# Performance work log

Hardware: AMD Instinct MI355X
Metric: run time of the kernel (lower is better)

The kernel has to match this reference:

```python
import jax, jax.numpy as jnp
from jax import lax
import numpy as np

D_MODEL = 1024
BATCH = 16
SEQ = 2048
DEPTH = 2
DEC_BATCH = 32
DEC_SEQ = 64

CHUNK = 64
N_EVEN = (DEPTH + 1) // 2
N_ODD = DEPTH // 2
EPS = 1e-6
A_HEADS = 16
A_KV_HEADS = 4
A_HEAD_DIM = 64
A_GROUP = A_HEADS // A_KV_HEADS
A_WIDTH = A_HEADS * A_HEAD_DIM
WINDOW = 128
WIN_CHUNKS = -(-WINDOW // CHUNK)
WIN_ROWS = WIN_CHUNKS * CHUNK
B_HEADS = 4
B_DK = 128
B_DV = 256
B_WIDTH = B_HEADS * B_DV
B_LOWRANK = 16
B_GATE_NORM = 16.0
C_WIDTH = 1536
C_BLOCKS = 8
C_BLOCK = C_WIDTH // C_BLOCKS
CONV_W = 4
LRU_C = 8.0
MIX_EVEN = A_WIDTH + B_WIDTH
SPLIT_EVEN = (A_WIDTH, A_KV_HEADS * A_HEAD_DIM, A_KV_HEADS * A_HEAD_DIM,
              B_HEADS * B_DK, B_HEADS * B_DK, B_WIDTH, B_LOWRANK, MIX_EVEN)
IN_EVEN = sum(SPLIT_EVEN)
IN_ODD = 2 * C_WIDTH


def _rmsnorm(x, g):
    xf = x.astype(jnp.float32)
    y = xf * lax.rsqrt(jnp.mean(xf * xf, axis=-1, keepdims=True) + EPS) * g.astype(jnp.float32)
    return y.astype(x.dtype)


def _split(z, sizes):
    offs = [int(o) for o in np.cumsum(sizes)[:-1]]
    return jnp.split(z, offs, axis=-1)


def _alibi_slopes():
    return 2.0 ** (-8.0 * jnp.arange(1, A_HEADS + 1, dtype=jnp.float32) / A_HEADS)


def _band(t):
    b, tl = t.shape[:2]
    nc = tl // CHUNK
    tp = jnp.pad(t, ((0, 0), (WIN_ROWS, 0), (0, 0), (0, 0)))
    tp = tp.reshape(b, nc + WIN_CHUNKS, CHUNK, t.shape[2], t.shape[3])
    return jnp.concatenate([tp[:, w:w + nc] for w in range(WIN_CHUNKS + 1)], axis=2)


def _sink_alibi_attention(qb, kb, vb, key_ok, sinks):
    lq, lk = qb.shape[2], kb.shape[2]
    s = jnp.einsum('bnikgd,bnjkd->bnkgij', qb, kb).astype(jnp.float32) * (A_HEAD_DIM ** -0.5)
    dist = jnp.abs(WIN_ROWS + jnp.arange(lq)[:, None] - jnp.arange(lk)[None, :]).astype(jnp.float32)
    slopes = _alibi_slopes().reshape(A_KV_HEADS, A_GROUP)
    s = s - slopes[:, :, None, None] * dist
    s = jnp.where(key_ok[None, :, None, None, None, :], s, jnp.float32(-1e30))
    sk = jnp.broadcast_to(sinks.astype(jnp.float32).reshape(A_KV_HEADS, A_GROUP)[:, :, None, None],
                          s.shape[:-1] + (1,))
    p = jax.nn.softmax(jnp.concatenate([s, sk], axis=-1), axis=-1)[..., :-1]
    o = jnp.einsum('bnkgij,bnjkd->bnikgd', p.astype(vb.dtype), vb)
    return o


def _gla(q, k, v, g, s0, blk):
    b, tl, h, dk = q.shape
    dv = v.shape[-1]
    n = tl // blk
    q = q.astype(jnp.float32).reshape(b, n, blk, h, dk)
    k = k.astype(jnp.float32).reshape(b, n, blk, h, dk)
    v = v.astype(jnp.float32).reshape(b, n, blk, h, dv)
    G = jnp.cumsum(g.reshape(b, n, blk, h, dk), axis=2)
    g_last = G[:, :, -1]
    qg = q * jnp.exp(G)
    kg = k * jnp.exp(-G)
    a = jnp.einsum('bnihd,bnjhd->bnhij', qg, kg)
    a = jnp.where(jnp.tril(jnp.ones((blk, blk), bool)), a, 0.0)
    o = jnp.einsum('bnhij,bnjhe->bnihe', a, v)
    kd = k * jnp.exp(g_last[:, :, None] - G)
    ds = jnp.einsum('bnjhd,bnjhe->bnhde', kd, v)

    def step(S, inp):
        dec, d = inp
        return jnp.exp(dec)[..., None] * S + d, S

    s_fin, s_in = lax.scan(step, s0, (jnp.moveaxis(g_last, 1, 0), jnp.moveaxis(ds, 1, 0)))
    o = o + jnp.einsum('bnihd,bnhde->bnihe', qg, jnp.moveaxis(s_in, 0, 1))
    return o.reshape(b, tl, h, dv), s_fin


def _even_layer(x, past, norm_g, w_in, w_lr, b_lr, sinks, gla_g, w_out):
    b, tl, _ = x.shape
    h = _rmsnorm(x, norm_g)
    z = h @ w_in
    aq, ak, av, bq, bk, bv, blr, gate = _split(z, SPLIT_EVEN)
    aq = aq.reshape(b, tl, A_KV_HEADS, A_GROUP, A_HEAD_DIM)
    ak = ak.reshape(b, tl, A_KV_HEADS, A_HEAD_DIM)
    av = av.reshape(b, tl, A_KV_HEADS, A_HEAD_DIM)
    if past is None:
        nc = tl // CHUNK
        qb = aq.reshape(b, nc, CHUNK, A_KV_HEADS, A_GROUP, A_HEAD_DIM)
        kb, vb = _band(ak), _band(av)
        key_pos = (jnp.arange(nc)[:, None] - WIN_CHUNKS) * CHUNK + jnp.arange(WIN_ROWS + CHUNK)[None, :]
        key_ok = key_pos >= 0
        new_k, new_v = ak[:, -WIN_ROWS:], av[:, -WIN_ROWS:]
        s0 = jnp.zeros((b, B_HEADS, B_DK, B_DV), jnp.float32)
        blk = CHUNK
    else:
        ck, cv, s0 = past
        qb = aq[:, None]
        kb = jnp.concatenate([ck.astype(ak.dtype), ak], axis=1)[:, None]
        vb = jnp.concatenate([cv.astype(av.dtype), av], axis=1)[:, None]
        key_ok = jnp.ones((1, WIN_ROWS + tl), bool)
        new_k, new_v = ak, av
        blk = tl
    ao = _sink_alibi_attention(qb, kb, vb, key_ok, sinks).reshape(b, tl, A_WIDTH)
    glog = jax.nn.log_sigmoid((blr @ w_lr + b_lr).astype(jnp.float32)) / B_GATE_NORM
    bo, s_new = _gla(bq.reshape(b, tl, B_HEADS, B_DK) * (B_DK ** -0.5),
                     bk.reshape(b, tl, B_HEADS, B_DK),
                     bv.reshape(b, tl, B_HEADS, B_DV),
                     glog.reshape(b, tl, B_HEADS, B_DK),
                     s0.astype(jnp.float32), blk)
    bo = _rmsnorm(bo, gla_g).reshape(b, tl, B_WIDTH).astype(x.dtype)
    y = jnp.concatenate([ao.astype(x.dtype), bo], axis=-1) * jax.nn.silu(gate)
    return x + y @ w_out, new_k, new_v, s_new


def _blockdiag(u, w, bias):
    b, tl = u.shape[:2]
    y = jnp.einsum('btnc,ncd->btnd', u.reshape(b, tl, C_BLOCKS, C_BLOCK), w)
    return y.reshape(b, tl, C_WIDTH) + bias


def _lin_comb(l, r):
    a1, b1 = l
    a2, b2 = r
    return a1 * a2, a2 * b1 + b2


def _odd_layer(x, hist, h0, norm_g, w_in, conv_w, conv_b, w_ra, b_ra, w_ri, b_ri, lam, w_out):
    b, tl, _ = x.shape
    h = _rmsnorm(x, norm_g)
    xb, gate = _split(h @ w_in, (C_WIDTH, C_WIDTH))
    xp = jnp.concatenate([hist.astype(xb.dtype), xb], axis=1)
    u = sum(xp[:, j:j + tl] * conv_w[j] for j in range(CONV_W)) + conv_b
    new_conv = xp[:, -(CONV_W - 1):]
    rg = jax.nn.sigmoid(_blockdiag(u, w_ra, b_ra).astype(jnp.float32))
    ig = jax.nn.sigmoid(_blockdiag(u, w_ri, b_ri).astype(jnp.float32))
    log_a = -LRU_C * rg * jax.nn.softplus(-lam.astype(jnp.float32))
    a = jnp.exp(log_a)
    bterm = jnp.sqrt(-jnp.expm1(2.0 * log_a)) * ig * u.astype(jnp.float32)
    bterm = bterm.at[:, 0].add(a[:, 0] * h0.astype(jnp.float32))
    _, hs = lax.associative_scan(_lin_comb, (a, bterm), axis=1)
    y = hs.astype(x.dtype) * jax.nn.silu(gate)
    return x + y @ w_out, new_conv, hs[:, -1]


def setup_inputs(seed: int = 0) -> dict:
    key = jax.random.key(seed)
    ks = jax.random.split(key, 32)
    f32 = jnp.float32
    nrm = lambda k, s, sc: jax.random.normal(k, s, f32) * sc
    u = jax.random.uniform(ks[26], (N_ODD, C_WIDTH), f32, 0.9, 0.999) ** (1.0 / LRU_C)
    return {
        "x_prompt": nrm(ks[0], (BATCH, SEQ, D_MODEL), 1.0),
        "x_sample": nrm(ks[1], (DEC_BATCH, DEC_SEQ, D_MODEL), 1.0),
        "cache_swa_k": nrm(ks[2], (N_EVEN, DEC_BATCH, WIN_ROWS, A_KV_HEADS, A_HEAD_DIM), 1.0),
        "cache_swa_v": nrm(ks[3], (N_EVEN, DEC_BATCH, WIN_ROWS, A_KV_HEADS, A_HEAD_DIM), 1.0),
        "state_gla": nrm(ks[4], (N_EVEN, DEC_BATCH, B_HEADS, B_DK, B_DV), 1.0),
        "cache_conv": nrm(ks[5], (N_ODD, DEC_BATCH, CONV_W - 1, C_WIDTH), 1.0),
        "state_lru": nrm(ks[6], (N_ODD, DEC_BATCH, C_WIDTH), 1.0),
        "norm_even": 1.0 + nrm(ks[7], (N_EVEN, D_MODEL), 0.02),
        "w_in_even": nrm(ks[8], (N_EVEN, D_MODEL, IN_EVEN), D_MODEL ** -0.5),
        "w_gate_lr": nrm(ks[9], (N_EVEN, B_LOWRANK, B_HEADS * B_DK), B_LOWRANK ** -0.5),
        "b_gate_lr": nrm(ks[10], (N_EVEN, B_HEADS * B_DK), 0.1),
        "sinks": nrm(ks[11], (N_EVEN, A_HEADS), 0.5),
        "gla_norm": 1.0 + nrm(ks[12], (N_EVEN, B_DV), 0.02),
        "w_out_even": nrm(ks[13], (N_EVEN, MIX_EVEN, D_MODEL), MIX_EVEN ** -0.5),
        "norm_odd": 1.0 + nrm(ks[14], (N_ODD, D_MODEL), 0.02),
        "w_in_odd": nrm(ks[15], (N_ODD, D_MODEL, IN_ODD), D_MODEL ** -0.5),
        "conv_w": nrm(ks[16], (N_ODD, CONV_W, C_WIDTH), CONV_W ** -0.5),
        "conv_b": nrm(ks[17], (N_ODD, C_WIDTH), 0.02),
        "w_rg_a": nrm(ks[18], (N_ODD, C_BLOCKS, C_BLOCK, C_BLOCK), C_BLOCK ** -0.5),
        "b_rg_a": nrm(ks[19], (N_ODD, C_WIDTH), 0.02),
        "w_rg_i": nrm(ks[20], (N_ODD, C_BLOCKS, C_BLOCK, C_BLOCK), C_BLOCK ** -0.5),
        "b_rg_i": nrm(ks[21], (N_ODD, C_WIDTH), 0.02),
        "lru_lambda": jnp.log(u / (1.0 - u)),
        "w_out_odd": nrm(ks[22], (N_ODD, C_WIDTH, D_MODEL), C_WIDTH ** -0.5),
        "norm_final": 1.0 + nrm(ks[23], (D_MODEL,), 0.02),
    }


def reference(x_prompt, x_sample, cache_swa_k, cache_swa_v, state_gla, cache_conv, state_lru,
              norm_even, w_in_even, w_gate_lr, b_gate_lr, sinks, gla_norm, w_out_even,
              norm_odd, w_in_odd, conv_w, conv_b, w_rg_a, b_rg_a, w_rg_i, b_rg_i, lru_lambda,
              w_out_odd, norm_final):
    xp, xs = x_prompt, x_sample
    pk, pv, pg, pc, pl = [], [], [], [], []
    sk, sv, sg, sc, sl = [], [], [], [], []
    for layer in range(DEPTH):
        if layer % 2 == 0:
            e = layer // 2
            wts = (norm_even[e], w_in_even[e], w_gate_lr[e], b_gate_lr[e], sinks[e], gla_norm[e], w_out_even[e])
            xp, k_, v_, s_ = _even_layer(xp, None, *wts)
            pk.append(k_); pv.append(v_); pg.append(s_)
            xs, k_, v_, s_ = _even_layer(xs, (cache_swa_k[e], cache_swa_v[e], state_gla[e]), *wts)
            sk.append(k_); sv.append(v_); sg.append(s_)
        else:
            o = layer // 2
            wts = (norm_odd[o], w_in_odd[o], conv_w[o], conv_b[o], w_rg_a[o], b_rg_a[o],
                   w_rg_i[o], b_rg_i[o], lru_lambda[o], w_out_odd[o])
            hist0 = jnp.zeros((xp.shape[0], CONV_W - 1, C_WIDTH), xp.dtype)
            h00 = jnp.zeros((xp.shape[0], C_WIDTH), jnp.float32)
            xp, c_, l_ = _odd_layer(xp, hist0, h00, *wts)
            pc.append(c_); pl.append(l_)
            xs, c_, l_ = _odd_layer(xs, cache_conv[o], state_lru[o], *wts)
            sc.append(c_); sl.append(l_)
    y_prompt = _rmsnorm(xp, norm_final)
    y_sample = _rmsnorm(xs, norm_final)
    new_swa_k_prompt = jnp.stack(pk)
    new_swa_v_prompt = jnp.stack(pv)
    new_gla_prompt = jnp.stack(pg)
    new_conv_prompt = jnp.stack(pc)
    new_lru_prompt = jnp.stack(pl)
    new_swa_k_sample = jnp.stack(sk)
    new_swa_v_sample = jnp.stack(sv)
    new_gla_sample = jnp.stack(sg)
    new_conv_sample = jnp.stack(sc)
    new_lru_sample = jnp.stack(sl)
    return (y_prompt, y_sample, new_swa_k_prompt, new_swa_v_prompt, new_gla_prompt, new_conv_prompt,
            new_lru_prompt, new_swa_k_sample, new_swa_v_sample, new_gla_sample, new_conv_sample,
            new_lru_sample)
```

## Files before the change

### kernel.hip

```cpp
#include <hip/hip_runtime.h>
#include <hip/hip_cooperative_groups.h>
#include <cstdio>
namespace cg = cooperative_groups;

#ifndef ONE_LAUNCH
#define ONE_LAUNCH 1
#endif

#define LAS __attribute__((address_space(3)))
typedef unsigned short bf16_t;
typedef short bf16x8 __attribute__((ext_vector_type(8)));
typedef short bf16x4 __attribute__((ext_vector_type(4)));
typedef float f32x4 __attribute__((ext_vector_type(4)));
typedef unsigned u32x4 __attribute__((ext_vector_type(4)));
typedef unsigned u32x2 __attribute__((ext_vector_type(2)));

constexpr int T_P = 32768, T_S = 2048, T = T_P + T_S, DM = 1024;
constexpr int NE_PAD = 6144;
constexpr int LDS_BYTES = 159744;
constexpr int NTHR = 512;
constexpr float EPS = 1e-6f;

constexpr size_t WS_WINE = 0;
constexpr size_t WS_WOUTE = WS_WINE + (size_t)NE_PAD * 1024 * 2;
// ... 286 lines not shown
#pragma unroll
        for (int it = 0; it < 8; ++it) {
            if (it + 2 < 8) { if ((it + 2) % 3 == 0) EOB_LOAD(0, it + 2); else if ((it + 2) % 3 == 1) EOB_LOAD(1, it + 2); else EOB_LOAD(2, it + 2); }
            const int ai = it >> 2, m = it & 3;
            const int row = row0 + ai * 128 + m * 16;
            float ss = 0.f;
#pragma unroll
            for (int bj = 0; bj < 2; ++bj)
#pragma unroll
                for (int n = 0; n < 2; ++n) {
                    const int col = col0 + bj * 128 + n * 16;
                    const u32x2 rw = r[it % 3][bj * 2 + n];
                    f32x4 v = acc[ai][bj][m][n];
                    v[0] += bflo(rw.x); v[1] += bfhi(rw.x); v[2] += bflo(rw.y); v[3] += bfhi(rw.y);
                    u32x2 w; w.x = cvt_pk_bf16(v[0], v[1]); w.y = cvt_pk_bf16(v[2], v[3]);
                    *(u32x2*)(xb + (size_t)row * 1024 + col) = w;
                    ss += v[0] * v[0] + v[1] * v[1] + v[2] * v[2] + v[3] * v[3];
                }
            ss += __shfl_xor(ss, 16); ss += __shfl_xor(ss, 32);
            if (fq == 0) atomicAdd(rowsq + row, ss);
        }
#undef EOB_LOAD
    }
};

struct EpiInOdd {
    static constexpr bool PERM = true;
    bf16_t* z2; const float* rowsq;
    __device__ __forceinline__ void operator()(const AccT& acc, const pg8::Unit& u, int wr, int wc, int fr, int fq) const {
        const int row0 = u.pm * 256 + wr * 64 + fr, col0 = u.pn * 256 + wc * 32 + 8 * fq;
        float rsv[8];
#pragma unroll
        for (int it = 0; it < 8; ++it) rsv[it] = rowsq[row0 + (it >> 2) * 128 + (it & 3) * 16];
#pragma unroll
        for (int ai = 0; ai < 2; ++ai)
#pragma unroll
            for (int m = 0; m < 4; ++m) {
                const int row = row0 + ai * 128 + m * 16; const float rs = rsqrtf(rsv[ai * 4 + m] * (1.f / 1024.f) + EPS);
#pragma unroll
                for (int bj = 0; bj < 2; ++bj) {
                    const f32x4 v0 = acc[ai][bj][m][0] * rs, v1 = acc[ai][bj][m][1] * rs;
                    u32x4 w; w.x = cvt_pk_bf16(v0[0], v0[1]); w.y = cvt_pk_bf16(v0[2], v0[3]); w.z = cvt_pk_bf16(v1[0], v1[1]); w.w = cvt_pk_bf16(v1[2], v1[3]);
                    *(u32x4*)(z2 + (size_t)row * 3072 + col0 + bj * 128) = w;
                }
            }
    }
};

struct EpiPartial {
    static constexpr bool PERM = false;
    float* P;
    __device__ __forceinline__ void operator()(const AccT& acc, const pg8::Unit& u, int wr, int wc, int fr, int fq) const {
        float* base = P + (size_t)u.aux * 65536 + (size_t)(wr * 64 + fr) * 256 + wc * 32 + 4 * fq;
#pragma unroll
        for (int ai = 0; ai < 2; ++ai)
#pragma unroll
            for (int m = 0; m < 4; ++m)
#pragma unroll
                for (int bj = 0; bj < 2; ++bj)
#pragma unroll
                    for (int n = 0; n < 2; ++n) *(f32x4*)(base + (size_t)(ai * 128 + m * 16) * 256 + bj * 128 + n * 16) = acc[ai][bj][m][n];
    }
};
__device__ __forceinline__ void splitk_reduce(const pg8::StaticOrder& S, int first, int nsl, const float* P, bf16_t* xb, float* rowsq) {
    const int lane = threadIdx.x & 63;
    const int gw = (int)((blockIdx.x * NTHR + threadIdx.x) >> 6), nw = (int)((gridDim.x * NTHR) >> 6);
    for (int ri = gw; ri < 32 * 256; ri += nw) {
        const int ui = ri >> 8, r = ri & 255;
        pg8::Unit u; S.map(first + ui, u);
        const int row = u.pm * 256 + r, col = u.pn * 256 + lane * 4;
        const u32x2 rw = *(const u32x2*)(xb + (size_t)row * 1024 + col);
        f32x4 v = {bflo(rw.x), bfhi(rw.x), bflo(rw.y), bfhi(rw.y)};
        for (int sl = 0; sl < nsl; ++sl) v += *(const f32x4*)(P + ((size_t)(sl * 32 + ui) * 256 + r) * 256 + lane * 4);
        u32x2 w; w.x = cvt_pk_bf16(v[0], v[1]); w.y = cvt_pk_bf16(v[2], v[3]);
        *(u32x2*)(xb + (size_t)row * 1024 + col) = w;
        float ss = v[0] * v[0] + v[1] * v[1] + v[2] * v[2] + v[3] * v[3];
#pragma unroll
        for (int o = 32; o >= 1; o >>= 1) ss += __shfl_xor(ss, o);
        if (lane == 0) atomicAdd(rowsq + row, ss);
    }
}

template <int MODE>
__device__ __forceinline__ void transpose_w(const float* __restrict__ src, int K, int Nsrc, bf16_t* __restrict__ dst, int Ndst, const float* __restrict__ gain, long gtid, long gsz) {
    const long total = (long)(K / 8) * Ndst;
#pragma unroll 4
    for (long it = gtid; it < total; it += gsz) {
        const int n = (int)(it % Ndst), k8 = (int)(it / Ndst);
        int sc = n;
        if (MODE == 1) { if (n < 3584) sc = n; else sc = n + 16; }
        u32x4 w = {0u, 0u, 0u, 0u};
        if (sc >= 0) {
            const float* s = src + (size_t)(k8 * 8) * Nsrc + sc;
            float v0 = s[0], v1 = s[(size_t)Nsrc], v2 = s[(size_t)2 * Nsrc], v3 = s[(size_t)3 * Nsrc], v4 = s[(size_t)4 * Nsrc], v5 = s[(size_t)5 * Nsrc], v6 = s[(size_t)6 * Nsrc], v7 = s[(size_t)7 * Nsrc];
            if (gain) { const f32x4 g0 = *(const f32x4*)(gain + k8 * 8), g1 = *(const f32x4*)(gain + k8 * 8 + 4); v0 *= g0[0]; v1 *= g0[1]; v2 *= g0[2]; v3 *= g0[3]; v4 *= g1[0]; v5 *= g1[1]; v6 *= g1[2]; v7 *= g1[3]; }
            w.x = cvt_pk_bf16(v0, v1); w.y = cvt_pk_bf16(v2, v3); w.z = cvt_pk_bf16(v4, v5); w.w = cvt_pk_bf16(v6, v7);
        }
        *(u32x4*)(dst + (size_t)n * K + k8 * 8) = w;
    }
}

__device__ __forceinline__ void phase0(const Params& p) {
    unsigned char* ws = p.ws;
    const long gtid = (long)blockIdx.x * NTHR + threadIdx.x, gsz = (long)gridDim.x * NTHR;
    transpose_w<1>(p.in[8], 1024, 5648, (bf16_t*)(ws + WS_WINE), 5632, p.in[7], gtid, gsz);
    for (long it = gtid; it < 128L * 512; it += gsz) {
        const int n = (int)(it & 511), k8 = (int)(it >> 9);
        float wl[16];
#pragma unroll
        for (int r = 0; r < 16; ++r) wl[r] = p.in[9][r * 512 + n];
        float v[8];
#pragma unroll
        for (int i = 0; i < 8; ++i) {
            const float* wr_ = p.in[8] + (size_t)(k8 * 8 + i) * 5648 + 3584;
            float a = 0.f;
#pragma unroll
            for (int r4 = 0; r4 < 4; ++r4) { const f32x4 x = *(const f32x4*)(wr_ + r4 * 4); a += x[0] * wl[r4 * 4] + x[1] * wl[r4 * 4 + 1] + x[2] * wl[r4 * 4 + 2] + x[3] * wl[r4 * 4 + 3]; }
            v[i] = a * p.in[7][k8 * 8 + i];
        }
        u32x4 w; w.x = cvt_pk_bf16(v[0], v[1]); w.y = cvt_pk_bf16(v[2], v[3]); w.z = cvt_pk_bf16(v[4], v[5]); w.w = cvt_pk_bf16(v[6], v[7]);
        *(u32x4*)((bf16_t*)(ws + WS_WINE) + (size_t)(5632 + n) * 1024 + k8 * 8) = w;
    }
    transpose_w<0>(p.in[13], 2048, 1024, (bf16_t*)(ws + WS_WOUTE), 1024, nullptr, gtid, gsz);
    transpose_w<0>(p.in[15], 1024, 3072, (bf16_t*)(ws + WS_WINO), 3072, p.in[14], gtid, gsz);
    transpose_w<0>(p.in[23], 1536, 1024, (bf16_t*)(ws + WS_WOUTO), 1024, nullptr, gtid, gsz);
    for (int nb = 0; nb < 8; ++nb) {
        transpose_w<0>(p.in[18] + nb * 192 * 192, 192, 192, (bf16_t*)(ws + WS_WA) + nb * 192 * 192, 192, nullptr, gtid, gsz);
        transpose_w<0>(p.in[20] + nb * 192 * 192, 192, 192, (bf16_t*)(ws + WS_WI) + nb * 192 * 192, 192, nullptr, gtid, gsz);
    }
    { float* z = (float*)(ws + WS_RSQ1); const long nz = (long)T * 2; for (long i = gtid; i < nz; i += gsz) z[i] = 0.f; }
    const int lane = threadIdx.x & 63; const int gw = (int)(gtid >> 6), nw = (int)(gsz >> 6);
    bf16_t* xb = (bf16_t*)(ws + WS_XB); float* rstd = (float*)(ws + WS_RSTD0);
#pragma unroll 4
    for (int row = gw; row < T; row += nw) {
        const float* xr = (row < T_P) ? p.in[0] + (size_t)row * 1024 : p.in[1] + (size_t)(row - T_P) * 1024;
        float ss = 0.f;
#pragma unroll
        for (int i = 0; i < 4; ++i) {
            const f32x4 v = *(const f32x4*)(xr + i * 256 + lane * 4);
            ss += v[0] * v[0] + v[1] * v[1] + v[2] * v[2] + v[3] * v[3];
            u32x2 w; w.x = cvt_pk_bf16(v[0], v[1]); w.y = cvt_pk_bf16(v[2], v[3]);
            *(u32x2*)(xb + (size_t)row * 1024 + i * 256 + lane * 4) = w;
        }
#pragma unroll
        for (int o = 32; o >= 1; o >>= 1) ss += __shfl_xor(ss, o);
        if (lane == 0) rstd[row] = rsqrtf(ss * (1.f / 1024.f) + EPS);
    }
}

__device__ __forceinline__ void attn_item(const Params& p, LAS unsigned char* L, int item, bf16_t* Yd, int ldd) {
    unsigned char* ws = p.ws;
    const int tid = threadIdx.x, lane = tid & 63, w = tid >> 6, r16 = lane & 15, q4 = lane >> 4;
    LAS bf16_t* Ks = (LAS bf16_t*)L;
    LAS bf16_t* Vs = (LAS bf16_t*)(L + 192 * 72 * 2);
    const unsigned vbase = (unsigned)(size_t)L + 192u * 72u * 2u;
    const bf16_t* Qb = (const bf16_t*)(ws + WS_Q); const bf16_t* Kb = (const bf16_t*)(ws + WS_K); const bf16_t* Vb = (const bf16_t*)(ws + WS_V);
    const bf16_t* Yb = (const bf16_t*)(ws + WS_GATE);
    const bool smp = item >= 2048;
    int b, c, kh; size_t row0;
    if (!smp) { kh = item & 3; c = (item >> 2) & 31; b = item >> 7; row0 = (size_t)b * 2048 + c * 64; }
    else { const int i2 = item - 2048; kh = i2 & 3; b = i2 >> 2; c = 0; row0 = (size_t)T_P + b * 64; }
    const int g = w >> 1, i0 = (w & 1) * 32, h = kh * 4 + g;
    bf16x8 qf[2][2];
#pragma unroll
    for (int qt = 0; qt < 2; ++qt) {
#pragma unroll
        for (int ks = 0; ks < 2; ++ks) qf[qt][ks] = *(const bf16x8*)(Qb + (row0 + i0 + qt * 16 + r16) * 1024 + h * 64 + ks * 32 + q4 * 8);
    }
#pragma unroll
    for (int i = 0; i < 3; ++i) {
        const int idx = tid + i * 512, key = idx >> 3, dg = idx & 7;
        u32x4 kv = {0u, 0u, 0u, 0u}, vv = {0u, 0u, 0u, 0u};
        if (!smp) {
            const int pos = c * 64 - 128 + key;
            if (pos >= 0) { const size_t r = (size_t)b * 2048 + pos; kv = *(const u32x4*)(Kb + r * 256 + kh * 64 + dg * 8); vv = *(const u32x4*)(Vb + r * 256 + kh * 64 + dg * 8); }
        } else {
            if (key < 128) {
                const size_t o = ((size_t)(b * 128 + key) * 4 + kh) * 64 + dg * 8;
                const f32x4 k0 = *(const f32x4*)(p.in[2] + o), k1 = *(const f32x4*)(p.in[2] + o + 4), v0 = *(const f32x4*)(p.in[3] + o), v1 = *(const f32x4*)(p.in[3] + o + 4);
                kv.x = cvt_pk_bf16(k0[0], k0[1]); kv.y = cvt_pk_bf16(k0[2], k0[3]); kv.z = cvt_pk_bf16(k1[0], k1[1]); kv.w = cvt_pk_bf16(k1[2], k1[3]);
                vv.x = cvt_pk_bf16(v0[0], v0[1]); vv.y = cvt_pk_bf16(v0[2], v0[3]); vv.z = cvt_pk_bf16(v1[0], v1[1]); vv.w = cvt_pk_bf16(v1[2], v1[3]);
            } else { const size_t r = (size_t)T_P + b * 64 + key - 128; kv = *(const u32x4*)(Kb + r * 256 + kh * 64 + dg * 8); vv = *(const u32x4*)(Vb + r * 256 + kh * 64 + dg * 8); }
        }
        *(LAS u32x4*)(Ks + key * 72 + dg * 8) = kv;
        *(LAS u32x4*)(Vs + key * 72 + dg * 8) = vv;
    }
    __syncthreads();
    const float slope = exp2f(-0.5f * (float)(h + 1)) * 1.4426950408889634f;
    const float sink = p.in[11][h] * 1.4426950408889634f;
    const unsigned va = vbase + (unsigned)(((q4 * 4 + (r16 >> 2)) * 72 + 4 * (r16 & 3)) * 2);
#pragma unroll 1
    for (int qt = 0; qt < 2; ++qt) {
        const int i = i0 + qt * 16 + r16;
        const bf16x8 qa = qt ? qf[1][0] : qf[0][0], qb = qt ? qf[1][1] : qf[0][1];
        u32x2 gv[4];
#pragma unroll
        for (int dt = 0; dt < 4; ++dt) gv[dt] = *(const u32x2*)(Yb + (row0 + i) * 2048 + h * 64 + dt * 16 + q4 * 4);
        f32x4 sacc[12];
#pragma unroll
        for (int kt = 0; kt < 12; ++kt) {
            const bf16x8 kf0 = *(const LAS bf16x8*)(Ks + (kt * 16 + r16) * 72 + q4 * 8), kf1 = *(const LAS bf16x8*)(Ks + (kt * 16 + r16) * 72 + 32 + q4 * 8);
            f32x4 a = {0.f, 0.f, 0.f, 0.f}; a = MFMA16(kf0, qa, a); a = MFMA16(kf1, qb, a); sacc[kt] = a;
        }
        const float dbase = (float)(128 + i - q4 * 4);
#pragma unroll
        for (int kt = 0; kt < 12; ++kt)
#pragma unroll
            for (int jj = 0; jj < 4; ++jj) sacc[kt][jj] = fmaf(-slope, fabsf(dbase - (float)(kt * 16 + jj)), sacc[kt][jj]);
        if (!smp && c < 2) {
#pragma unroll
            for (int kt = 0; kt < 8; ++kt)
// ... 253 lines not shown
__device__ __forceinline__ void phase2a(const Params& p, LAS unsigned char* L) {
#ifndef NO_PREP
    {
        PrepRegs RA, RB; const int G = gridDim.x; int it = blockIdx.x;
        if (it < 2176) prep_load(p, it, RA);
        while (it < 2176) {
            int nx = it + G; gla_prep_item(p, L, it, RA, nx < 2176 ? nx : -1, RB); it = nx;
            if (it >= 2176) break;
            nx = it + G; gla_prep_item(p, L, it, RB, nx < 2176 ? nx : -1, RA); it = nx;
        }
    }
#endif
#ifndef NO_ATTN
    for (int it = gridDim.x - 1 - blockIdx.x; it < 2176; it += gridDim.x) attn_item(p, L, it, (bf16_t*)(p.ws + WS_GATE), 2048);
#endif
}
__device__ __forceinline__ void phase2b(const Params& p, LAS unsigned char* L) {
#ifndef NO_SCAN
#ifdef PROBE_SCAN2
    for (int it = blockIdx.x; it < 768; it += gridDim.x) gla_scan_item(p, L, it, true);
#endif
    if (gridDim.x == 256) {
        const int xcd = blockIdx.x & 7, loc = blockIdx.x >> 3;
        const int base = (xcd * 8 + (loc >> 2)) * 4 + (loc & 3);
        gla_scan_item(p, L, base, false); gla_scan_item(p, L, 256 + base, false); gla_scan_item(p, L, 512 + base, false);
    } else {
        for (int it = blockIdx.x; it < 768; it += gridDim.x) gla_scan_item(p, L, it, false);
    }
#endif
}

__device__ __forceinline__ void phase3(const Params& p) {
    unsigned char* ws = p.ws;
    const bf16_t* BV = (const bf16_t*)(ws + WS_BV); bf16_t* Yb = (bf16_t*)(ws + WS_GATE); const float* BOSQP = (const float*)((unsigned char*)p.out + SC_SQ);
    const float* gg = p.in[12];
    const long gtid = (long)blockIdx.x * NTHR + threadIdx.x, gsz = (long)gridDim.x * NTHR;
    const long total = (long)T * 128;
    for (long it = gtid; it < total; it += gsz) {
        const long row = it >> 7; const int c8 = (int)(it & 127) * 8, h = c8 >> 8;
        float sq;
        { const f32x4 s0 = *(const f32x4*)(BOSQP + row * 64 + h * 16), s1 = *(const f32x4*)(BOSQP + row * 64 + h * 16 + 4), s2 = *(const f32x4*)(BOSQP + row * 64 + h * 16 + 8), s3 = *(const f32x4*)(BOSQP + row * 64 + h * 16 + 12);
          sq = ((s0[0] + s0[1]) + (s0[2] + s0[3])) + ((s1[0] + s1[1]) + (s1[2] + s1[3])) + ((s2[0] + s2[1]) + (s2[2] + s2[3])) + ((s3[0] + s3[1]) + (s3[2] + s3[3])); }
        const float rs = rsqrtf(sq * (1.f / 256.f) + EPS);
        const u32x4 bo = *(const u32x4*)(BV + row * 1024 + c8);
        const u32x4 gt = *(const u32x4*)(Yb + row * 2048 + 1024 + c8);
        const f32x4 g0 = *(const f32x4*)(gg + (c8 & 255)), g1 = *(const f32x4*)(gg + (c8 & 255) + 4);
        u32x4 o;
        o.x = cvt_pk_bf16(bflo(bo.x) * rs * g0[0] * siluf(bflo(gt.x)), bfhi(bo.x) * rs * g0[1] * siluf(bfhi(gt.x)));
        o.y = cvt_pk_bf16(bflo(bo.y) * rs * g0[2] * siluf(bflo(gt.y)), bfhi(bo.y) * rs * g0[3] * siluf(bfhi(gt.y)));
        o.z = cvt_pk_bf16(bflo(bo.z) * rs * g1[0] * siluf(bflo(gt.z)), bfhi(bo.z) * rs * g1[1] * siluf(bfhi(gt.z)));
        o.w = cvt_pk_bf16(bflo(bo.w) * rs * g1[2] * siluf(bflo(gt.w)), bfhi(bo.w) * rs * g1[3] * siluf(bfhi(gt.w)));
        *(u32x4*)(Yb + row * 2048 + 1024 + c8) = o;
    }
}

__device__ __forceinline__ void lru_item(const Params& p, LAS unsigned char* L, int item) {
    unsigned char* ws = p.ws;
    const int tid = threadIdx.x, lane = tid & 63, w = tid >> 6, r16 = lane & 15, q4 = lane >> 4;
    LAS bf16_t* Wl = (LAS bf16_t*)L;
    LAS bf16_t* U = (LAS bf16_t*)(L + 76800);
    LAS float* Aa = (LAS float*)(L + 102400);
    LAS float* Bb = (LAS float*)(L + 126976);
    LAS float* SP = (LAS float*)(L + 151552);
    LAS float* SH = (LAS float*)(L + 153088);
    LAS float* HC = (LAS float*)(L + 154624);
    LAS float* CW = (LAS float*)(L + 155392);
    const bool smp = item >= 256;
    const int i2 = smp ? item - 256 : item;
    const int b = i2 >> 4, nb = (i2 >> 1) & 7, hf = i2 & 1;
    const int nch = smp ? 1 : 32;
    const unsigned rbase = smp ? (unsigned)T_P + b * 64 : (unsigned)b * 2048;
    const bf16_t* Z2 = (const bf16_t*)(ws + WS_Z2); bf16_t* Y2 = (bf16_t*)(ws + WS_Y2);
    const bf16_t* WA = (const bf16_t*)(ws + WS_WA) + nb * 192 * 192; const bf16_t* WI = (const bf16_t*)(ws + WS_WI) + nb * 192 * 192;
    for (int idx = tid; idx < 192 * 24; idx += NTHR) {
        const int r = idx / 24, g8 = idx % 24;
        const bf16_t* src = (r < 96) ? WA + (size_t)(hf * 96 + r) * 192 + g8 * 8 : WI + (size_t)(hf * 96 + r - 96) * 192 + g8 * 8;
        *(LAS u32x4*)(Wl + r * 200 + g8 * 8) = *(const u32x4*)src;
    }
    const bool cthr = tid < 384;
    const int cgp = tid % 24, tq = (tid / 24) & 15;
    const int chc = nb * 192 + cgp * 8;
    for (int idx = tid; idx < 5 * 192; idx += NTHR) { const int j = idx / 192, cc = idx % 192; CW[idx] = (j < 4) ? p.in[16][j * 1536 + nb * 192 + cc] : p.in[17][nb * 192 + cc]; }
    const int mt = w & 3, pg = w >> 2;
    float bra[3], bri[3], sp[3];
#pragma unroll
    for (int cp = 0; cp < 3; ++cp) {
        const int ch = nb * 192 + hf * 96 + (pg * 3 + cp) * 16 + r16;
        bra[cp] = p.in[19][ch]; bri[cp] = p.in[21][ch];
        const float lam = p.in[22][ch];
        sp[cp] = 8.f * (fmaxf(-lam, 0.f) + log1pf(__expf(-fabsf(lam))));
    }
    if (tid < 96) HC[tid] = smp ? p.in[6][b * 1536 + nb * 192 + hf * 96 + tid] : 0.f;
    const int sch0 = tid % 96, sseg0 = (tid / 96) & 3;
    const int ot0 = tid / 12, og0 = tid % 12, ot1 = (tid + 512) / 12, og1 = (tid + 512) % 12;
    const bool o1 = tid < 256;
    const int och0 = nb * 192 + hf * 96 + og0 * 8, och1 = nb * 192 + hf * 96 + og1 * 8;
    lds_barrier();
    u32x4 xr[7]; u32x4 pg0, pg1 = {0u, 0u, 0u, 0u};
#pragma unroll
    for (int r = 0; r < 7; ++r) {
        xr[r] = (u32x4){0u, 0u, 0u, 0u};
        const int pos = 4 * tq - 3 + r;
        if (cthr) {
            if (pos >= 0) xr[r] = *(const u32x4*)(Z2 + (unsigned)((rbase + pos) * 3072u + chc));
            else if (smp) {
                const float* hp = p.in[5] + ((size_t)b * 3 + (3 + pos)) * 1536 + chc;
                const f32x4 h0 = *(const f32x4*)hp, h1 = *(const f32x4*)(hp + 4);
                xr[r].x = cvt_pk_bf16(h0[0], h0[1]); xr[r].y = cvt_pk_bf16(h0[2], h0[3]); xr[r].z = cvt_pk_bf16(h1[0], h1[1]); xr[r].w = cvt_pk_bf16(h1[2], h1[3]);
            }
        }
    }
    pg0 = *(const u32x4*)(Z2 + (unsigned)((rbase + ot0) * 3072u + 1536 + och0));
    if (o1) pg1 = *(const u32x4*)(Z2 + (unsigned)((rbase + ot1) * 3072u + 1536 + och1));
    u32x4 so0 = {0u, 0u, 0u, 0u}, so1 = {0u, 0u, 0u, 0u}; unsigned sr = 0; bool spend = false;
    for (int ci = 0; ci < nch; ++ci) {
        const unsigned r0 = rbase + (unsigned)ci * 64;
        const bool more = (ci + 1 < nch);
        int sch = sch0, sseg = sseg0;
        asm volatile("" : "+v"(sch), "+v"(sseg));
        if (cthr) {
            float xv[7][8];
#pragma unroll
            for (int r = 0; r < 7; ++r) unpack8(xr[r], xv[r]);
            if (hf == 0 && !more && tq == 15) {
                float* oc = p.out + (smp ? O_CS : O_CP) + (size_t)b * 3 * 1536 + chc;
#pragma unroll
                for (int r = 0; r < 3; ++r) { *(f32x4*)(oc + r * 1536) = (f32x4){xv[4 + r][0], xv[4 + r][1], xv[4 + r][2], xv[4 + r][3]}; *(f32x4*)(oc + r * 1536 + 4) = (f32x4){xv[4 + r][4], xv[4 + r][5], xv[4 + r][6], xv[4 + r][7]}; }
            }
            float cw[5][8];
#pragma unroll
            for (int j = 0; j < 5; ++j) { const f32x4 c0 = *(const LAS f32x4*)(CW + j * 192 + cgp * 8), c1 = *(const LAS f32x4*)(CW + j * 192 + cgp * 8 + 4);
                cw[j][0] = c0[0]; cw[j][1] = c0[1]; cw[j][2] = c0[2]; cw[j][3] = c0[3]; cw[j][4] = c1[0]; cw[j][5] = c1[1]; cw[j][6] = c1[2]; cw[j][7] = c1[3]; }
#pragma unroll
            for (int tk = 0; tk < 4; ++tk) {
                float acc[8];
#pragma unroll
                for (int e = 0; e < 8; ++e) acc[e] = fmaf(xv[tk + 3][e], cw[3][e], fmaf(xv[tk + 2][e], cw[2][e], fmaf(xv[tk + 1][e], cw[1][e], fmaf(xv[tk][e], cw[0][e], cw[4][e]))));
                u32x4 uw; uw.x = cvt_pk_bf16(acc[0], acc[1]); uw.y = cvt_pk_bf16(acc[2], acc[3]); uw.z = cvt_pk_bf16(acc[4], acc[5]); uw.w = cvt_pk_bf16(acc[6], acc[7]);
                *(LAS u32x4*)(U + (4 * tq + tk) * 200 + cgp * 8) = uw;
            }
            if (more) {
#pragma unroll
                for (int r = 0; r < 7; ++r) xr[r] = *(const u32x4*)(Z2 + (unsigned)((r0 + 64 + 4 * tq - 3 + r) * 3072u + chc));
            }
        }
        lds_barrier();
        if (spend) { *(u32x4*)(Y2 + (unsigned)((sr + ot0) * 1536u + och0)) = so0; if (o1) *(u32x4*)(Y2 + (unsigned)((sr + ot1) * 1536u + och1)) = so1; }
        f32x4 ga[3], gi[3];
#pragma unroll
        for (int cp = 0; cp < 3; ++cp) { ga[cp] = (f32x4){0.f, 0.f, 0.f, 0.f}; gi[cp] = (f32x4){0.f, 0.f, 0.f, 0.f}; }
#pragma unroll 2
        for (int ks = 0; ks < 6; ++ks) {
            const bf16x8 uf = *(const LAS bf16x8*)(U + (mt * 16 + r16) * 200 + ks * 32 + q4 * 8);
#pragma unroll
            for (int cp = 0; cp < 3; ++cp) {
                const int ct = pg * 3 + cp;
                const bf16x8 wa = *(const LAS bf16x8*)(Wl + (ct * 16 + r16) * 200 + ks * 32 + q4 * 8), wi = *(const LAS bf16x8*)(Wl + (96 + ct * 16 + r16) * 200 + ks * 32 + q4 * 8);
                ga[cp] = MFMA16(uf, wa, ga[cp]); gi[cp] = MFMA16(uf, wi, gi[cp]);
            }
        }
#pragma unroll
        for (int cp = 0; cp < 3; ++cp) {
            const int cl = (pg * 3 + cp) * 16 + r16;
#pragma unroll
            for (int jj = 0; jj < 4; ++jj) {
                const int t = mt * 16 + q4 * 4 + jj;
                const float rg = sigmf(ga[cp][jj] + bra[cp]), ig = sigmf(gi[cp][jj] + bri[cp]);
                const float z = rg * sp[cp];
                const float a = __expf(-z);
                const float z2 = z + z;
                const float om = (z2 < 0.05f) ? z2 * (1.f - z2 * (0.5f - z2 * (0.16666667f - z2 * 0.041666668f))) : 1.f - a * a;
                const float uu = bf2f(U[t * 200 + hf * 96 + cl]);
                Aa[t * 96 + cl] = a; Bb[t * 96 + cl] = __builtin_amdgcn_sqrtf(om) * ig * uu;
            }
        }
        lds_barrier();
        if (cthr) {
            float P = 1.f, H = 0.f;
#pragma unroll
            for (int t = 0; t < 16; ++t) { const float a = Aa[(sseg * 16 + t) * 96 + sch]; H = a * H + Bb[(sseg * 16 + t) * 96 + sch]; P *= a; }
            SP[sseg * 96 + sch] = P; SH[sseg * 96 + sch] = H;
        }
        lds_barrier();
        if (cthr) {
            float hh = HC[(ci & 1) * 96 + sch];
#pragma unroll
            for (int sg = 0; sg < 3; ++sg) if (sg < sseg) hh = SP[sg * 96 + sch] * hh + SH[sg * 96 + sch];
#pragma unroll
            for (int t = 0; t < 16; ++t) { hh = Aa[(sseg * 16 + t) * 96 + sch] * hh + Bb[(sseg * 16 + t) * 96 + sch]; Bb[(sseg * 16 + t) * 96 + sch] = hh; }
            if (sseg == 3) HC[((ci + 1) & 1) * 96 + sch] = hh;
        }
        lds_barrier();
        {
            const f32x4 h0 = *(const LAS f32x4*)(Bb + ot0 * 96 + og0 * 8), h1 = *(const LAS f32x4*)(Bb + ot0 * 96 + og0 * 8 + 4);
            u32x4 o;
            o.x = cvt_pk_bf16(h0[0] * siluf(bflo(pg0.x)), h0[1] * siluf(bfhi(pg0.x)));
            o.y = cvt_pk_bf16(h0[2] * siluf(bflo(pg0.y)), h0[3] * siluf(bfhi(pg0.y)));
            o.z = cvt_pk_bf16(h1[0] * siluf(bflo(pg0.z)), h1[1] * siluf(bfhi(pg0.z)));
            o.w = cvt_pk_bf16(h1[2] * siluf(bflo(pg0.w)), h1[3] * siluf(bfhi(pg0.w)));
            so0 = o;
            if (more) pg0 = *(const u32x4*)(Z2 + (unsigned)((r0 + 64 + ot0) * 3072u + 1536 + och0));
        }
        if (o1) {
            const f32x4 h0 = *(const LAS f32x4*)(Bb + ot1 * 96 + og1 * 8), h1 = *(const LAS f32x4*)(Bb + ot1 * 96 + og1 * 8 + 4);
            u32x4 o;
            o.x = cvt_pk_bf16(h0[0] * siluf(bflo(pg1.x)), h0[1] * siluf(bfhi(pg1.x)));
            o.y = cvt_pk_bf16(h0[2] * siluf(bflo(pg1.y)), h0[3] * siluf(bfhi(pg1.y)));
            o.z = cvt_pk_bf16(h1[0] * siluf(bflo(pg1.z)), h1[1] * siluf(bfhi(pg1.z)));
            o.w = cvt_pk_bf16(h1[2] * siluf(bflo(pg1.w)), h1[3] * siluf(bfhi(pg1.w)));
            so1 = o;
            if (more) pg1 = *(const u32x4*)(Z2 + (unsigned)((r0 + 64 + ot1) * 3072u + 1536 + och1));
        }
        sr = r0; spend = true;
        lds_barrier();
    }
    if (spend) { *(u32x4*)(Y2 + (unsigned)((sr + ot0) * 1536u + och0)) = so0; if (o1) *(u32x4*)(Y2 + (unsigned)((sr + ot1) * 1536u + och1)) = so1; }
    if (tid < 96) p.out[(smp ? O_LS : O_LP) + (size_t)b * 1536 + nb * 192 + hf * 96 + tid] = HC[(nch & 1) * 96 + tid];
    lds_barrier();
}

__device__ __forceinline__ void phase6(const Params& p, LAS unsigned char* L) {
    if (gridDim.x == 256) {
        const int xcd = blockIdx.x & 7, loc = blockIdx.x >> 3;
        const int pair = xcd * 16 + (loc >> 1), hf = loc & 1;
        lru_item(p, L, pair * 2 + hf); lru_item(p, L, 256 + pair * 2 + hf); lru_item(p, L, 512 + pair * 2 + hf);
    } else {
        for (int it = blockIdx.x; it < 768; it += gridDim.x) lru_item(p, L, it);
    }
}

__device__ __forceinline__ void phase8(const Params& p) {
    const float* rsq = (const float*)(p.ws + WS_RSQ2); const float* g = p.in[24]; float* y = p.out; const bf16_t* xb = (const bf16_t*)(p.ws + WS_XB);
    const long gtid = (long)blockIdx.x * NTHR + threadIdx.x, gsz = (long)gridDim.x * NTHR;
    const long total = (long)T * 128;
    for (long it = gtid; it < total; it += gsz) {
        const long row = it >> 7; const int c8 = (int)(it & 127) * 8;
        const float rs = rsqrtf(rsq[row] * (1.f / 1024.f) + EPS);
        const u32x4 xw = *(const u32x4*)(xb + row * 1024 + c8);
        const f32x4 g0 = *(const f32x4*)(g + c8), g1 = *(const f32x4*)(g + c8 + 4);
        f32x4 o0, o1;
        o0[0] = bflo(xw.x) * rs * g0[0]; o0[1] = bfhi(xw.x) * rs * g0[1]; o0[2] = bflo(xw.y) * rs * g0[2]; o0[3] = bfhi(xw.y) * rs * g0[3];
        o1[0] = bflo(xw.z) * rs * g1[0]; o1[1] = bfhi(xw.z) * rs * g1[1]; o1[2] = bflo(xw.w) * rs * g1[2]; o1[3] = bfhi(xw.w) * rs * g1[3];
        *(f32x4*)(y + row * 1024 + c8) = o0; *(f32x4*)(y + row * 1024 + c8 + 4) = o1;
    }
}

#define XB_TMO      128
#define XB_XCNT(j)  (256  + 64 * (j))
#define XB_XSUB(j)  (1280 + 64 * (j))
#define XB_XGEN(j)  (2304 + 64 * (j))
#define XB_TOP      3328
#define XB_TOPGEN   3392
#define XCD_BAR_WORDS 3456
#define XB_SPIN_CAP (1u << 18)
__device__ __forceinline__ unsigned xb_ld(unsigned* p)              { return __hip_atomic_load(p, __ATOMIC_RELAXED, __HIP_MEMORY_SCOPE_AGENT); }
__device__ __forceinline__ unsigned xb_add(unsigned* p, unsigned v) { return __hip_atomic_fetch_add(p, v, __ATOMIC_RELAXED, __HIP_MEMORY_SCOPE_AGENT); }
__device__ __forceinline__ unsigned xb_xcc_id() { return (unsigned)__builtin_amdgcn_s_getreg((3 << 11) | 20) & 0xFu; }
#define XB_SPIN(cond, bar) do { unsigned _sp = 0; while (cond) { __builtin_amdgcn_s_sleep(1); \
    if ((++_sp & 255u) == 0u) { if (xb_ld(&(bar)[XB_TMO])) break; if (_sp > XB_SPIN_CAP) { atomicAdd(&(bar)[XB_TMO], 1u); break; } } } } while (0)
struct XcdBarrier { unsigned* bar; unsigned x; volatile LAS unsigned* st; };
__device__ __forceinline__ XcdBarrier xcd_barrier_post(unsigned* bar, volatile LAS unsigned* st) {
    XcdBarrier b; b.bar = bar; b.x = xb_xcc_id(); b.st = st;
    if (threadIdx.x == 0) (void)xb_add(&bar[XB_XCNT(b.x)], 1u);
    return b;
}
__device__ __forceinline__ void xcd_barrier_complete(unsigned* bar, unsigned x, unsigned& nloc, unsigned& nx) {
    const unsigned G = gridDim.x * gridDim.y * gridDim.z;
    unsigned sum, cnt, mine, sp = 0u;
    for (;;) {
        sum = 0u; cnt = 0u; mine = 0u;
#pragma unroll
        for (unsigned j = 0; j < 16; ++j) { const unsigned c = xb_ld(&bar[XB_XCNT(j)]); sum += c; cnt += (c > 0u) ? 1u : 0u; mine = (j == x) ? c : mine; }
        if (sum == G) break;
        __builtin_amdgcn_s_sleep(1);
        if ((++sp & 255u) == 0u) { if (xb_ld(&bar[XB_TMO])) break; if (sp > XB_SPIN_CAP) { atomicAdd(&bar[XB_TMO], 1u); break; } }
    }
    nloc = mine > 0u ? mine : 1u; nx = cnt > 0u ? cnt : 1u;
}
__device__ __forceinline__ void xcd_barrier(const XcdBarrier& b) {
    asm volatile("s_waitcnt vmcnt(0)" ::: "memory");
    __syncthreads();
    if (threadIdx.x == 0) {
        unsigned* bar = b.bar;
        __builtin_amdgcn_s_waitcnt(0);
        unsigned nloc = b.st[0], nx = b.st[1];
        if (nloc == 0u) { xcd_barrier_complete(bar, b.x, nloc, nx); b.st[0] = nloc; b.st[1] = nx; }
        const unsigned old = xb_add(&bar[XB_XSUB(b.x)], 1u);
// ... 135 lines not shown
```

Before: 1.550 ms.

## Restructure RG-LRU chunk scan to two-pass prefix form and fold log2e into gates

```diff
diff --git a/kernel.hip b/kernel.hip
--- a/kernel.hip
+++ b/kernel.hip
@@ -392,7 +392,7 @@
 }
 
 template <int MODE>
-__device__ __forceinline__ void transpose_w(const float* __restrict__ src, int K, int Nsrc, bf16_t* __restrict__ dst, int Ndst, const float* __restrict__ gain, long gtid, long gsz) {
+__device__ __forceinline__ void transpose_w(const float* __restrict__ src, int K, int Nsrc, bf16_t* __restrict__ dst, int Ndst, const float* __restrict__ gain, long gtid, long gsz, float wscale = 1.f) {
     const long total = (long)(K / 8) * Ndst;
 #pragma unroll 4
     for (long it = gtid; it < total; it += gsz) {
@@ -404,7 +404,7 @@
             const float* s = src + (size_t)(k8 * 8) * Nsrc + sc;
             float v0 = s[0], v1 = s[(size_t)Nsrc], v2 = s[(size_t)2 * Nsrc], v3 = s[(size_t)3 * Nsrc], v4 = s[(size_t)4 * Nsrc], v5 = s[(size_t)5 * Nsrc], v6 = s[(size_t)6 * Nsrc], v7 = s[(size_t)7 * Nsrc];
             if (gain) { const f32x4 g0 = *(const f32x4*)(gain + k8 * 8), g1 = *(const f32x4*)(gain + k8 * 8 + 4); v0 *= g0[0]; v1 *= g0[1]; v2 *= g0[2]; v3 *= g0[3]; v4 *= g1[0]; v5 *= g1[1]; v6 *= g1[2]; v7 *= g1[3]; }
-            w.x = cvt_pk_bf16(v0, v1); w.y = cvt_pk_bf16(v2, v3); w.z = cvt_pk_bf16(v4, v5); w.w = cvt_pk_bf16(v6, v7);
+            w.x = cvt_pk_bf16(v0 * wscale, v1 * wscale); w.y = cvt_pk_bf16(v2 * wscale, v3 * wscale); w.z = cvt_pk_bf16(v4 * wscale, v5 * wscale); w.w = cvt_pk_bf16(v6 * wscale, v7 * wscale);
         }
         *(u32x4*)(dst + (size_t)n * K + k8 * 8) = w;
     }
@@ -435,8 +435,8 @@
     transpose_w<0>(p.in[15], 1024, 3072, (bf16_t*)(ws + WS_WINO), 3072, p.in[14], gtid, gsz);
     transpose_w<0>(p.in[23], 1536, 1024, (bf16_t*)(ws + WS_WOUTO), 1024, nullptr, gtid, gsz);
     for (int nb = 0; nb < 8; ++nb) {
-        transpose_w<0>(p.in[18] + nb * 192 * 192, 192, 192, (bf16_t*)(ws + WS_WA) + nb * 192 * 192, 192, nullptr, gtid, gsz);
-        transpose_w<0>(p.in[20] + nb * 192 * 192, 192, 192, (bf16_t*)(ws + WS_WI) + nb * 192 * 192, 192, nullptr, gtid, gsz);
+        transpose_w<0>(p.in[18] + nb * 192 * 192, 192, 192, (bf16_t*)(ws + WS_WA) + nb * 192 * 192, 192, nullptr, gtid, gsz, 1.4426950408889634f);
+        transpose_w<0>(p.in[20] + nb * 192 * 192, 192, 192, (bf16_t*)(ws + WS_WI) + nb * 192 * 192, 192, nullptr, gtid, gsz, 1.4426950408889634f);
     }
     { float* z = (float*)(ws + WS_RSQ1); const long nz = (long)T * 2; for (long i = gtid; i < nz; i += gsz) z[i] = 0.f; }
     const int lane = threadIdx.x & 63; const int gw = (int)(gtid >> 6), nw = (int)(gsz >> 6);
@@ -856,13 +856,14 @@
     const int chc = nb * 192 + cgp * 8;
     for (int idx = tid; idx < 5 * 192; idx += NTHR) { const int j = idx / 192, cc = idx % 192; CW[idx] = (j < 4) ? p.in[16][j * 1536 + nb * 192 + cc] : p.in[17][nb * 192 + cc]; }
     const int mt = w & 3, pg = w >> 2;
-    float bra[3], bri[3], sp[3];
+    float bra[3], bri[3], sp[3], spl[3];
 #pragma unroll
     for (int cp = 0; cp < 3; ++cp) {
         const int ch = nb * 192 + hf * 96 + (pg * 3 + cp) * 16 + r16;
-        bra[cp] = p.in[19][ch]; bri[cp] = p.in[21][ch];
+        bra[cp] = p.in[19][ch] * 1.4426950408889634f; bri[cp] = p.in[21][ch] * 1.4426950408889634f;
         const float lam = p.in[22][ch];
-        sp[cp] = 8.f * (fmaxf(-lam, 0.f) + log1pf(__expf(-fabsf(lam))));
+        sp[cp] = 16.f * (fmaxf(-lam, 0.f) + log1pf(__expf(-fabsf(lam))));
+        spl[cp] = sp[cp] * (0.5f * 1.4426950408889634f);
     }
     if (tid < 96) HC[tid] = smp ? p.in[6][b * 1536 + nb * 192 + hf * 96 + tid] : 0.f;
     const int sch0 = tid % 96, sseg0 = (tid / 96) & 3;
@@ -939,10 +940,9 @@
 #pragma unroll
             for (int jj = 0; jj < 4; ++jj) {
                 const int t = mt * 16 + q4 * 4 + jj;
-                const float rg = sigmf(ga[cp][jj] + bra[cp]), ig = sigmf(gi[cp][jj] + bri[cp]);
-                const float z = rg * sp[cp];
-                const float a = __expf(-z);
-                const float z2 = z + z;
+                const float rg = rcpf_(1.f + __builtin_amdgcn_exp2f(-(ga[cp][jj] + bra[cp]))), ig = rcpf_(1.f + __builtin_amdgcn_exp2f(-(gi[cp][jj] + bri[cp])));
+                const float a = __builtin_amdgcn_exp2f(-(rg * spl[cp]));
+                const float z2 = rg * sp[cp];
                 const float om = (z2 < 0.05f) ? z2 * (1.f - z2 * (0.5f - z2 * (0.16666667f - z2 * 0.041666668f))) : 1.f - a * a;
                 const float uu = bf2f(U[t * 200 + hf * 96 + cl]);
                 Aa[t * 96 + cl] = a; Bb[t * 96 + cl] = __builtin_amdgcn_sqrtf(om) * ig * uu;
@@ -952,21 +952,25 @@
         if (cthr) {
             float P = 1.f, H = 0.f;
 #pragma unroll
-            for (int t = 0; t < 16; ++t) { const float a = Aa[(sseg * 16 + t) * 96 + sch]; H = a * H + Bb[(sseg * 16 + t) * 96 + sch]; P *= a; }
+            for (int t = 0; t < 16; ++t) {
+                const int ix = (sseg * 16 + t) * 96 + sch;
+                const float a = Aa[ix]; H = a * H + Bb[ix]; P *= a; Aa[ix] = P; Bb[ix] = H;
+            }
             SP[sseg * 96 + sch] = P; SH[sseg * 96 + sch] = H;
         }
         lds_barrier();
-        if (cthr) {
-            float hh = HC[(ci & 1) * 96 + sch];
-#pragma unroll
-            for (int sg = 0; sg < 3; ++sg) if (sg < sseg) hh = SP[sg * 96 + sch] * hh + SH[sg * 96 + sch];
-#pragma unroll
-            for (int t = 0; t < 16; ++t) { hh = Aa[(sseg * 16 + t) * 96 + sch] * hh + Bb[(sseg * 16 + t) * 96 + sch]; Bb[(sseg * 16 + t) * 96 + sch] = hh; }
-            if (sseg == 3) HC[((ci + 1) & 1) * 96 + sch] = hh;
+        if (tid < 96) {
+            float cc = HC[(ci & 1) * 96 + tid];
+            const float p0 = SP[tid], p1 = SP[96 + tid], p2 = SP[192 + tid], p3 = SP[288 + tid];
+            const float h0 = SH[tid], h1 = SH[96 + tid], h2 = SH[192 + tid], h3 = SH[288 + tid];
+            SP[tid] = cc; cc = p0 * cc + h0; SP[96 + tid] = cc; cc = p1 * cc + h1; SP[192 + tid] = cc; cc = p2 * cc + h2; SP[288 + tid] = cc; cc = p3 * cc + h3;
+            HC[((ci + 1) & 1) * 96 + tid] = cc;
         }
         lds_barrier();
         {
-            const f32x4 h0 = *(const LAS f32x4*)(Bb + ot0 * 96 + og0 * 8), h1 = *(const LAS f32x4*)(Bb + ot0 * 96 + og0 * 8 + 4);
+            const int ix = ot0 * 96 + og0 * 8, cx = (ot0 >> 4) * 96 + og0 * 8;
+            f32x4 h0 = *(const LAS f32x4*)(Bb + ix), h1 = *(const LAS f32x4*)(Bb + ix + 4);
+            h0 += *(const LAS f32x4*)(Aa + ix) * *(const LAS f32x4*)(SP + cx); h1 += *(const LAS f32x4*)(Aa + ix + 4) * *(const LAS f32x4*)(SP + cx + 4);
             u32x4 o;
             o.x = cvt_pk_bf16(h0[0] * siluf(bflo(pg0.x)), h0[1] * siluf(bfhi(pg0.x)));
             o.y = cvt_pk_bf16(h0[2] * siluf(bflo(pg0.y)), h0[3] * siluf(bfhi(pg0.y)));
@@ -976,7 +980,9 @@
             if (more) pg0 = *(const u32x4*)(Z2 + (unsigned)((r0 + 64 + ot0) * 3072u + 1536 + och0));
         }
         if (o1) {
-            const f32x4 h0 = *(const LAS f32x4*)(Bb + ot1 * 96 + og1 * 8), h1 = *(const LAS f32x4*)(Bb + ot1 * 96 + og1 * 8 + 4);
+            const int ix = ot1 * 96 + og1 * 8, cx = (ot1 >> 4) * 96 + og1 * 8;
+            f32x4 h0 = *(const LAS f32x4*)(Bb + ix), h1 = *(const LAS f32x4*)(Bb + ix + 4);
+            h0 += *(const LAS f32x4*)(Aa + ix) * *(const LAS f32x4*)(SP + cx); h1 += *(const LAS f32x4*)(Aa + ix + 4) * *(const LAS f32x4*)(SP + cx + 4);
             u32x4 o;
             o.x = cvt_pk_bf16(h0[0] * siluf(bflo(pg1.x)), h0[1] * siluf(bfhi(pg1.x)));
             o.y = cvt_pk_bf16(h0[2] * siluf(bflo(pg1.y)), h0[3] * siluf(bfhi(pg1.y)));
```

After: 1.530 ms. Within noise of the previous version (-1.3%).
